# Performance work log

Measured on AMD Instinct MI355X. Metric: run time of the kernel, lower is better.

## Reference

```python
"""Hybrid bidirectional encoder block: parallel short gated convolution (LFM2/Hymba style)
and Conformer convolution module branches, Griffin-style per-channel sigmoid merge, one output
projection, adaLN conditioning, pre-RMSNorm, plain residual, final RMSNorm.

Inputs:  x (BATCH, SEQ, D_MODEL) float32, c (BATCH, D_MODEL) float32, plus parameters.
Output:  (BATCH, SEQ, D_MODEL).
"""
import jax, jax.numpy as jnp
from jax import lax
import numpy as np

D_MODEL = 1024
BATCH = 8
SEQ = 4096
DEPTH = 1

W_A = 1024
W_B = 1024
K_A = 3
K_B = 31
EPS = 1e-6
SPLIT_SIZES = (W_A, W_A, W_A, W_A, W_B, W_B, W_B, D_MODEL, D_MODEL)
D_IN = sum(SPLIT_SIZES)


def rms_norm(x, gain):
    xf = x.astype(jnp.float32)
    y = xf * lax.rsqrt(jnp.mean(xf * xf, axis=-1, keepdims=True) + EPS)
    return (y * gain.astype(jnp.float32)).astype(x.dtype)


def layer_norm(x, gain, bias):
    xf = x.astype(jnp.float32)
    mu = jnp.mean(xf, axis=-1, keepdims=True)
    var = jnp.mean(jnp.square(xf - mu), axis=-1, keepdims=True)
    y = (xf - mu) * lax.rsqrt(var + EPS)
    return (y * gain.astype(jnp.float32) + bias.astype(jnp.float32)).astype(x.dtype)


def depthwise_conv_centred(u, w):
    """u: (B, S, C), w: (K, C) with K odd; zero-padded centred depthwise convolution over S."""
    k, ch = w.shape
    pad = (k - 1) // 2
    return lax.conv_general_dilated(
        u, w[:, None, :].astype(u.dtype), window_strides=(1,), padding=[(pad, pad)],
        dimension_numbers=("NWC", "WIO", "NWC"), feature_group_count=ch)


def split_columns(p):
    idx = np.cumsum(np.array(SPLIT_SIZES))[:-1].tolist()
    return jnp.split(p, idx, axis=-1)


def setup_inputs(seed: int = 0) -> dict:
    key = jax.random.key(seed)
    ks = jax.random.split(key, 20)
    f32 = jnp.float32

    def nrm(k, shape, scale):
        return jax.random.normal(k, shape, f32) * scale

    L, D = DEPTH, D_MODEL
    return {
        "x": nrm(ks[0], (BATCH, SEQ, D), 1.0),
        "c": nrm(ks[1], (BATCH, D), 1.0),
        "norm_gain": 1.0 + nrm(ks[2], (L, D), 0.02),
        "w_ada": nrm(ks[3], (L, D, 3 * D), 0.5 * D ** -0.5),
        "b_ada": nrm(ks[4], (L, 3 * D), 0.02),
        "w_in": nrm(ks[5], (L, D, D_IN), D ** -0.5),
        "b_merge": nrm(ks[6], (L, 2 * D), 0.02),
        "conv_a_w": nrm(ks[7], (L, K_A, W_A), K_A ** -0.5),
        "w_out_a": nrm(ks[8], (L, W_A, D), W_A ** -0.5),
        "conv_b_w": nrm(ks[9], (L, K_B, W_B), K_B ** -0.5),
        "conv_b_bias": nrm(ks[10], (L, W_B), 0.02),
        "ln_b_gain": 1.0 + nrm(ks[11], (L, W_B), 0.02),
        "ln_b_bias": nrm(ks[12], (L, W_B), 0.02),
        "w_out_b": nrm(ks[13], (L, W_B, D), W_B ** -0.5),
        "b_out_b": nrm(ks[14], (L, D), 0.02),
        "w_o": nrm(ks[15], (L, D, D), D ** -0.5),
        "final_gain": 1.0 + nrm(ks[16], (D,), 0.02),
    }


def reference(x, c, norm_gain, w_ada, b_ada, w_in, b_merge, conv_a_w, w_out_a,
              conv_b_w, conv_b_bias, ln_b_gain, ln_b_bias, w_out_b, b_out_b, w_o,
              final_gain):
    c_act = jax.nn.silu(c)
    for l in range(DEPTH):
        mod = c_act @ w_ada[l] + b_ada[l]
        shift, scale, gate = jnp.split(mod, 3, axis=-1)
        h = rms_norm(x, norm_gain[l]) * (1.0 + scale[:, None, :]) + shift[:, None, :]

        proj = h @ w_in[l]
        b_a, c_a, v_a, z_a, a_b, g_b, z_b, m_a, m_b = split_columns(proj)
        bm_a, bm_b = jnp.split(b_merge[l], 2, axis=-1)

        y_a = b_a * depthwise_conv_centred(c_a * v_a, conv_a_w[l])
        y_a = (y_a * jax.nn.silu(z_a)) @ w_out_a[l]

        u_b = a_b * jax.nn.sigmoid(g_b)
        u_b = depthwise_conv_centred(u_b, conv_b_w[l]) + conv_b_bias[l]
        u_b = jax.nn.silu(layer_norm(u_b, ln_b_gain[l], ln_b_bias[l]))
        y_b = (u_b * jax.nn.silu(z_b)) @ w_out_b[l] + b_out_b[l]

        merged = jax.nn.sigmoid(m_a + bm_a) * y_a + jax.nn.sigmoid(m_b + bm_b) * y_b
        x = x + gate[:, None, :] * (merged @ w_o[l])
    return rms_norm(x, final_gain)
```

## Files before the change

kernel.hip:

```cpp
#include <hip/hip_runtime.h>
#include <hip/hip_cooperative_groups.h>
#include <cstdio>
namespace cg = cooperative_groups;

#ifndef N_LAUNCHES
#define N_LAUNCHES 1
#endif

#define LAS __attribute__((address_space(3)))
typedef unsigned short bf16_t;
typedef short bf16x8 __attribute__((ext_vector_type(8)));
typedef float f32x4 __attribute__((ext_vector_type(4)));
typedef unsigned u32x4 __attribute__((ext_vector_type(4)));
typedef unsigned u32x2 __attribute__((ext_vector_type(2)));

constexpr int D = 1024, NBATCH = 8, SEQ = 4096, M = NBATCH * SEQ, DIN = 9216;
constexpr float EPS = 1e-6f;
constexpr int LDS_BYTES = 131072 + 16;

constexpr size_t WS_W1T = 0;
constexpr size_t WS_WAB = WS_W1T + (size_t)DIN * D * 2;
constexpr size_t WS_WOT = WS_WAB + (size_t)2 * D * D * 2;
constexpr size_t WS_MOD = WS_WOT + (size_t)D * D * 2;
constexpr size_t WS_BAR = WS_MOD + 98304;
constexpr size_t WS_ACT = WS_MOD + 131072;
constexpr size_t SLOT = (size_t)M * D * 2;
constexpr size_t WS_END = WS_ACT + 7 * SLOT;

__device__ __forceinline__ float bflo(unsigned u) { return __uint_as_float(u << 16); }
__device__ __forceinline__ float bfhi(unsigned u) { return __uint_as_float(u & 0xffff0000u); }
__device__ __forceinline__ unsigned cvt_pk_bf16(float lo, float hi) { unsigned r; asm("v_cvt_pk_bf16_f32 %0, %1, %2" : "=v"(r) : "v"(lo), "v"(hi)); return r; }
__device__ __forceinline__ float sigm(float x) { return __builtin_amdgcn_rcpf(1.0f + __builtin_amdgcn_exp2f(-1.44269504f * x)); }
__device__ __forceinline__ float silu(float x) { return x * sigm(x); }
__device__ __forceinline__ void unpack8(const u32x4 v, float (&f)[8]) {
    f[0] = bflo(v.x); f[1] = bfhi(v.x); f[2] = bflo(v.y); f[3] = bfhi(v.y); f[4] = bflo(v.z); f[5] = bfhi(v.z); f[6] = bflo(v.w); f[7] = bfhi(v.w);
}
__device__ __forceinline__ u32x4 pack8(const float (&f)[8]) {
    u32x4 o; o.x = cvt_pk_bf16(f[0], f[1]); o.y = cvt_pk_bf16(f[2], f[3]); o.z = cvt_pk_bf16(f[4], f[5]); o.w = cvt_pk_bf16(f[6], f[7]); return o;
}
__device__ __forceinline__ float wave_sum(float v) {
#pragma unroll
    for (int o = 1; o < 64; o <<= 1) v += __shfl_xor(v, o);
    return v;
}
__device__ __forceinline__ float half_sum(float v) {
#pragma unroll
    for (int o = 1; o < 32; o <<= 1) v += __shfl_xor(v, o);
    return v;
}

namespace pg8 {
constexpr int BM = 256, BK = 64, HALF = 128, HTB = HALF * BK * 2, STAGE_BYTES = 8 * HTB, NXCD = 8, WGM = 8;
__host__ __device__ __forceinline__ int lds_byte(int r, int c) { const int st = (r >> 4) * 2 + (c >> 5), rr = r & 15, cc = c & 31, ob = rr * 64 + cc * 2; return st * 1024 + (ob ^ (((ob >> 9) & 1) << 5)); }
__host__ __device__ __forceinline__ void stage_rc(int b, int& R, int& C) { const int st = b / 1024, sb = b % 1024, swz = sb ^ (((sb >> 9) & 1) << 5); R = (st >> 1) * 16 + swz / 64; C = (st & 1) * 32 + (swz % 64) / 2; }
__host__ __device__ __forceinline__ int perm32(int rho) { const int n = rho >> 4, i = rho & 15; return 8 * (i >> 2) + 4 * n + (i & 3); }

struct Unit { int pm, pn; };
struct Gemm { const bf16_t* A; const bf16_t* Bt; int M, N, K; };

struct StaticOrder {
    int nM, nN, nwg, G, c;
    __device__ void init(int M_, int N_, int G_, int c_) { nM = M_ / BM; nN = N_ / BM; nwg = nM * nN; G = G_; c = c_; }
    __device__ bool map(long L, Unit& u) const {
        if (L >= nwg) return false;
        int wgid = (int)L; { const int q = nwg / NXCD, r = nwg % NXCD, xcd = wgid % NXCD, off = wgid / NXCD; wgid = (xcd < r ? xcd * (q + 1) : r * (q + 1) + (xcd - r) * q) + off; }
        const int nig = WGM * nN, gid = wgid / nig, fm = gid * WGM, gsz = (nM - fm) < WGM ? (nM - fm) : WGM;
        u.pm = fm + ((wgid % nig) % gsz); u.pn = (wgid % nig) / gsz; return true;
    }
    __device__ bool next(int i, Unit& u) const { return map((long)i * G + c, u); }
    __device__ __forceinline__ void a_ready(const Unit&) const {}
    __device__ __forceinline__ void done(const Unit&) const {}
};
struct PairOrder : StaticOrder {
    __device__ bool next(int i, Unit& u) const {
        const int j = i >> 1, h = i & 1;
        if (!map((long)j * G + c, u)) return false;
        u.pm += h * nM; u.pn += h * nN; return true;
    }
};

template <class Epi, class Sched, bool ALIGN_EPI = false, bool SP2 = false>
__device__ __forceinline__ void gemm_phase(LAS unsigned char* lds, const Gemm g, const Sched& S, const Epi& E) {
    const int tid = threadIdx.x, wid = __builtin_amdgcn_readfirstlane(tid >> 6), lane = tid & 63, wr = wid >> 2, wc = wid & 3, fr = lane & 15, fq = lane >> 4;
    const int K = g.K, nt = K / BK;
    unsigned voffA[2], voffB[2];
#pragma unroll
    for (int i = 0; i < 2; ++i) { int R, C; stage_rc(tid * 16 + i * 8192, R, C); const int Rb = Epi::PERM ? ((R & ~31) + perm32(R & 31)) : R;
        voffA[i] = (unsigned)(R * K + C) * 2u; voffB[i] = (unsigned)(Rb * K + C) * 2u; }
    const size_t kstep = (size_t)(BK * 2);
    const size_t hstep = (size_t)HALF * K * 2;
    const size_t tstep = 2 * hstep;
    const unsigned ldsw = (unsigned)wid * 1024u;
    const int aoff = lds_byte(wr * 64 + fr, fq * 8), boff = lds_byte(wc * 32 + fr, fq * 8);
#define PG8_SA(b, h) (((b) * 2 + (h)) * HTB)
#define PG8_SB(b, h) ((4 + (b) * 2 + (h)) * HTB)
#define PG8_STAGE(bufoff, gbase, voff) do { _Pragma("unroll") for (int _i = 0; _i < 2; ++_i) \
        __builtin_amdgcn_global_load_lds((const unsigned*)((const char*)(gbase) + (voff)[_i]), (LAS unsigned*)(lds + (bufoff) + ldsw + _i * 8192), 16, 0, 0); } while (0)
#define PG8_LDA(dst, b, h) do { _Pragma("unroll") for (int m = 0; m < 4; ++m) _Pragma("unroll") for (int k = 0; k < 2; ++k) dst[m][k] = *(const LAS bf16x8*)(lds + PG8_SA(b, h) + aoff + m * 2048 + k * 1024); } while (0)
#define PG8_LDB(dst, b, h) do { _Pragma("unroll") for (int n = 0; n < 2; ++n) _Pragma("unroll") for (int k = 0; k < 2; ++k) dst[n][k] = *(const LAS bf16x8*)(lds + PG8_SB(b, h) + boff + n * 2048 + k * 1024); } while (0)
#define PG8_MMA(ai, bj, At, Bt) do { __builtin_amdgcn_s_setprio(1); _Pragma("unroll") for (int m = 0; m < 4; ++m) _Pragma("unroll") for (int n = 0; n < 2; ++n) _Pragma("unroll") for (int k = 0; k < 2; ++k) \
        acc[ai][bj][m][n] = __builtin_amdgcn_mfma_f32_16x16x32_bf16(Bt[n][k], At[m][k], acc[ai][bj][m][n], 0, 0, 0); __builtin_amdgcn_s_setprio(0); } while (0)
#define PG8_WAIT_V(n) asm volatile("s_waitcnt vmcnt(" #n ")" ::: "memory")
#define PG8_WAIT_L(n) asm volatile("s_waitcnt lgkmcnt(" #n ")" ::: "memory")
#define PG8_BAR __builtin_amdgcn_s_barrier()
#define PG8_SCHED __builtin_amdgcn_sched_barrier(0)
    Unit cur, nxt; int ui = 0;
    if (!S.next(0, cur)) return;
    f32x4 acc[2][2][4][2];
#pragma unroll
    for (int a = 0; a < 2; ++a)
#pragma unroll
        for (int b = 0; b < 2; ++b)
#pragma unroll
            for (int m = 0; m < 4; ++m)
#pragma unroll
                for (int n = 0; n < 2; ++n) acc[a][b][m][n] = (f32x4){0.f, 0.f, 0.f, 0.f};
    bf16x8 At[4][2], B0[2][2], B1[2][2];
    const char* cA = (const char*)g.A + (size_t)cur.pm * tstep; const char* cB = (const char*)g.Bt + (size_t)cur.pn * tstep;
    S.a_ready(cur);
    if constexpr (SP2) {
        PG8_STAGE(PG8_SB(0, 0), cB, voffB); PG8_STAGE(PG8_SB(0, 1), cB + hstep, voffB); PG8_STAGE(PG8_SA(0, 0), cA, voffA); PG8_STAGE(PG8_SA(0, 1), cA + hstep, voffA);
        if (wr == 1) PG8_BAR;
        PG8_WAIT_V(2); PG8_BAR;
        PG8_STAGE(PG8_SB(1, 0), cB + kstep, voffB); PG8_STAGE(PG8_SA(1, 0), cA + kstep, voffA); PG8_STAGE(PG8_SB(1, 1), cB + hstep + kstep, voffB);
        PG8_WAIT_V(6); PG8_BAR;
    } else {
        PG8_STAGE(PG8_SB(0, 0), cB, voffB); PG8_STAGE(PG8_SA(0, 0), cA, voffA); PG8_STAGE(PG8_SB(0, 1), cB + hstep, voffB); PG8_STAGE(PG8_SA(0, 1), cA + hstep, voffA);
        if (wr == 1) PG8_BAR;
        PG8_WAIT_V(4); PG8_BAR;
        PG8_STAGE(PG8_SB(1, 0), cB + kstep, voffB); PG8_STAGE(PG8_SA(1, 0), cA + kstep, voffA); PG8_STAGE(PG8_SB(1, 1), cB + hstep + kstep, voffB);
        PG8_WAIT_V(6); PG8_BAR;
    }
    for (;;) {
        const bool has_next = S.next(ui + 1, nxt);
        const char* nA = has_next ? (const char*)g.A + (size_t)nxt.pm * tstep : cA; const char* nB = has_next ? (const char*)g.Bt + (size_t)nxt.pn * tstep : cB;
        for (int t = 0; t < nt; t += 2) {
            const bool last = (t == nt - 2);
            const char* a1 = cA + (size_t)(t + 1) * kstep;
            const char* a2 = last ? nA : cA + (size_t)(t + 2) * kstep; const char* b2 = last ? nB : cB + (size_t)(t + 2) * kstep;
            const char* a3 = a2 + kstep; const char* b3 = b2 + kstep;
            if (last && has_next) S.a_ready(nxt);
            if constexpr (SP2) {
            PG8_LDB(B0, 0, 0); PG8_LDB(B1, 0, 1); PG8_SCHED; PG8_LDA(At, 0, 0); PG8_STAGE(PG8_SA(1, 1), a1 + hstep, voffA);
            PG8_WAIT_V(8); PG8_WAIT_L(0); PG8_BAR; PG8_MMA(0, 0, At, B0); PG8_MMA(0, 1, At, B1); PG8_BAR; PG8_SCHED;
            PG8_LDA(At, 0, 1); PG8_STAGE(PG8_SB(0, 0), b2, voffB); PG8_STAGE(PG8_SB(0, 1), b2 + hstep, voffB); PG8_STAGE(PG8_SA(0, 0), a2, voffA);
            PG8_WAIT_V(8); PG8_WAIT_L(0); PG8_BAR; PG8_MMA(1, 0, At, B0); PG8_MMA(1, 1, At, B1); PG8_BAR; PG8_SCHED;
            PG8_LDB(B0, 1, 0); PG8_LDB(B1, 1, 1); PG8_SCHED; PG8_LDA(At, 1, 0); PG8_STAGE(PG8_SA(0, 1), a2 + hstep, voffA);
            PG8_WAIT_V(8); PG8_WAIT_L(0); PG8_BAR; PG8_MMA(0, 0, At, B0); PG8_MMA(0, 1, At, B1); PG8_BAR; PG8_SCHED;
            PG8_LDA(At, 1, 1); PG8_STAGE(PG8_SB(1, 0), b3, voffB); PG8_STAGE(PG8_SB(1, 1), b3 + hstep, voffB); PG8_STAGE(PG8_SA(1, 0), a3, voffA);
            PG8_WAIT_V(8); PG8_WAIT_L(0); PG8_BAR; PG8_MMA(1, 0, At, B0); PG8_MMA(1, 1, At, B1); PG8_BAR; PG8_SCHED;
            } else {
            PG8_LDB(B0, 0, 0); PG8_SCHED; PG8_LDA(At, 0, 0); PG8_STAGE(PG8_SA(1, 1), a1 + hstep, voffA);
            PG8_WAIT_L(8); PG8_BAR; PG8_WAIT_L(0); PG8_MMA(0, 0, At, B0); PG8_BAR; PG8_SCHED;
            PG8_LDB(B1, 0, 1); PG8_STAGE(PG8_SB(0, 0), b2, voffB);
            PG8_BAR; PG8_WAIT_L(0); PG8_MMA(0, 1, At, B1); PG8_BAR;
            PG8_LDA(At, 0, 1); PG8_STAGE(PG8_SA(0, 0), a2, voffA);
            PG8_BAR; PG8_WAIT_L(0); PG8_MMA(1, 0, At, B0); PG8_BAR; PG8_SCHED;
            PG8_STAGE(PG8_SB(0, 1), b2 + hstep, voffB);
            PG8_WAIT_V(6); PG8_BAR; PG8_MMA(1, 1, At, B1); PG8_BAR;
            PG8_LDB(B0, 1, 0); PG8_SCHED; PG8_LDA(At, 1, 0); PG8_STAGE(PG8_SA(0, 1), a2 + hstep, voffA);
            PG8_WAIT_L(8); PG8_BAR; PG8_WAIT_L(0); PG8_MMA(0, 0, At, B0); PG8_BAR; PG8_SCHED;
            PG8_LDB(B1, 1, 1); PG8_STAGE(PG8_SB(1, 0), b3, voffB);
            PG8_BAR; PG8_WAIT_L(0); PG8_MMA(0, 1, At, B1); PG8_BAR;
            PG8_LDA(At, 1, 1); PG8_STAGE(PG8_SA(1, 0), a3, voffA);
            PG8_BAR; PG8_WAIT_L(0); PG8_MMA(1, 0, At, B0); PG8_BAR; PG8_SCHED;
            PG8_STAGE(PG8_SB(1, 1), b3 + hstep, voffB);
            PG8_WAIT_V(6); PG8_BAR; PG8_MMA(1, 1, At, B1); PG8_BAR;
            }
        }
        if constexpr (ALIGN_EPI) { if (wr == 0) PG8_BAR; }
        E(acc, cur, wr, wc, fr, fq); S.done(cur);
        if (!has_next) break;
#pragma unroll
        for (int a = 0; a < 2; ++a)
#pragma unroll
            for (int b = 0; b < 2; ++b)
#pragma unroll
                for (int m = 0; m < 4; ++m)
#pragma unroll
                    for (int n = 0; n < 2; ++n) acc[a][b][m][n] = (f32x4){0.f, 0.f, 0.f, 0.f};
        cur = nxt; cA = nA; cB = nB; ++ui;
        if constexpr (ALIGN_EPI) { if (wr == 1) PG8_BAR; }
    }
    PG8_WAIT_V(0);
    if constexpr (!ALIGN_EPI) { if (wr == 0) PG8_BAR; }
    PG8_BAR;
#undef PG8_SA
#undef PG8_SB
#undef PG8_STAGE
#undef PG8_LDA
#undef PG8_LDB
#undef PG8_MMA
#undef PG8_WAIT_V
#undef PG8_WAIT_L
#undef PG8_BAR
#undef PG8_SCHED
}
}


struct Epi1 {
    static constexpr bool PERM = true;
    bf16_t* act;
    template <int MODE> __device__ __forceinline__ void pair(const f32x4 (&acc)[2][2][4][2], bf16_t* O, int row0, int col0) const {
#pragma unroll
        for (int ai = 0; ai < 2; ++ai)
#pragma unroll
            for (int m = 0; m < 4; ++m) {
                float r[8];
#pragma unroll
                for (int n = 0; n < 2; ++n)
#pragma unroll
                    for (int j = 0; j < 4; ++j) { const float a = acc[ai][0][m][n][j], b = acc[ai][1][m][n][j];
                        r[4 * n + j] = MODE == 0 ? a * b : (MODE == 1 ? a * silu(b) : a * sigm(b)); }
                *(u32x4*)(O + (size_t)(row0 + ai * 128 + m * 16) * D + col0) = pack8(r);
            }
    }
    template <int MODE> __device__ __forceinline__ void single(const f32x4 (&acc)[2][2][4][2], bf16_t* O, int row0, int col0) const {
#pragma unroll
        for (int bj = 0; bj < 2; ++bj)
#pragma unroll
            for (int ai = 0; ai < 2; ++ai)
#pragma unroll
                for (int m = 0; m < 4; ++m) {
                    float r[8];
#pragma unroll
                    for (int j = 0; j < 4; ++j) { const float v0 = acc[ai][bj][m][0][j], v1 = acc[ai][bj][m][1][j];
                        r[j] = MODE == 0 ? silu(v0) : v0; r[4 + j] = MODE == 0 ? silu(v1) : v1; }
                    *(u32x4*)(O + (size_t)(row0 + ai * 128 + m * 16) * D + col0 + bj * 128) = pack8(r);
                }
    }
    __device__ __forceinline__ void operator()(const f32x4 (&acc)[2][2][4][2], const pg8::Unit& u, int wr, int wc, int fr, int fq) const {
        const int row0 = u.pm * 256 + wr * 64 + fr, tile = u.pn;
        if (tile < 24) {
            const int grp = tile >> 3, col0 = 128 * (tile & 7) + wc * 32 + 8 * fq;
            if (grp == 0) pair<0>(acc, act + 1 * (SLOT / 2), row0, col0);
            else if (grp == 1) pair<1>(acc, act + 2 * (SLOT / 2), row0, col0);
            else pair<2>(acc, act + 4 * (SLOT / 2), row0, col0);
        } else {
            const int t2 = tile - 24, g2 = t2 >> 2, col0 = 256 * (t2 & 3) + wc * 32 + 8 * fq;
            if (g2 == 0) single<0>(acc, act + 3 * (SLOT / 2), row0, col0);
            else single<1>(acc, act + (4 + g2) * (SLOT / 2), row0, col0);
        }
    }
};

struct EpiY {
    static constexpr bool PERM = true;
    bf16_t* Y;
    __device__ __forceinline__ void operator()(const f32x4 (&acc)[2][2][4][2], const pg8::Unit& u, int wr, int wc, int fr, int fq) const {
        const int row0 = u.pm * 256 + wr * 64 + fr, col0 = (u.pn & 3) * 256 + wc * 32 + 8 * fq;
#pragma unroll
        for (int bj = 0; bj < 2; ++bj)
#pragma unroll
            for (int ai = 0; ai < 2; ++ai)
#pragma unroll
                for (int m = 0; m < 4; ++m) {
                    float r[8];
#pragma unroll
                    for (int j = 0; j < 4; ++j) { r[j] = acc[ai][bj][m][0][j]; r[4 + j] = acc[ai][bj][m][1][j]; }
                    *(u32x4*)(Y + (size_t)(row0 + ai * 128 + m * 16) * D + col0 + bj * 128) = pack8(r);
                }
    }
};
__device__ __forceinline__ int w1_srccol(int nc) {
    const int tile = nc >> 8, within = nc & 255;
    if (tile < 24) { const int grp = tile >> 3, half = within >> 7, ch = 128 * (tile & 7) + (within & 127);
        const int split = grp == 0 ? (half ? 2 : 1) : (grp == 1 ? (half ? 3 : 0) : (half ? 5 : 4));
        return split * 1024 + ch; }
    const int t2 = tile - 24;
    return (6 + (t2 >> 2)) * 1024 + 256 * (t2 & 3) + within;
}
__device__ __forceinline__ void transpose_item(const float* W, int ldw, int srccol0, bf16_t* WT, int row0, int k0, LAS float* scr, int lane) {
#pragma unroll 8
    for (int i = 0; i < 32; ++i) { const int kk = 2 * i + (lane >> 5); scr[kk * 33 + (lane & 31)] = W[(size_t)(k0 + kk) * ldw + srccol0 + (lane & 31)]; }
    asm volatile("s_waitcnt lgkmcnt(0)" ::: "memory");
    const int c = lane & 7;
#pragma unroll
    for (int j = 0; j < 4; ++j) { const int n = (lane >> 3) + 8 * j; const LAS float* s = scr + (8 * c) * 33 + n;
        u32x4 o; o.x = cvt_pk_bf16(s[0 * 33], s[1 * 33]); o.y = cvt_pk_bf16(s[2 * 33], s[3 * 33]); o.z = cvt_pk_bf16(s[4 * 33], s[5 * 33]); o.w = cvt_pk_bf16(s[6 * 33], s[7 * 33]);
        *(u32x4*)(WT + (size_t)(row0 + n) * D + k0 + 8 * c) = o; }
    asm volatile("s_waitcnt lgkmcnt(0)" ::: "memory");
}
__device__ __forceinline__ void p0_phase(LAS unsigned char* lds, const float* c, const float* w_ada, const float* b_ada, unsigned char* ws, int G) {
    const int tid = threadIdx.x, lane = tid & 63, wave = tid >> 6;
    float* mod = (float*)(ws + WS_MOD);
    for (int item = blockIdx.x; item < 192; item += G) {
        LAS float* cact = (LAS float*)lds;
        LAS float* red = (LAS float*)(lds + 32768);
        for (int i = tid; i < NBATCH * D; i += 512) cact[i] = silu(c[i]);
        __syncthreads();
        const int col = tid & 15, kg = tid >> 4, j = item * 16 + col;
        float a[8];
#pragma unroll
        for (int b = 0; b < 8; ++b) a[b] = 0.f;
#pragma unroll 8
        for (int kk = 0; kk < 32; ++kk) { const int k = kg * 32 + kk; const float w = w_ada[(size_t)k * (3 * D) + j];
#pragma unroll
            for (int b = 0; b < 8; ++b) a[b] = fmaf(cact[b * D + k], w, a[b]); }
#pragma unroll
        for (int b = 0; b < 8; ++b) red[(b * 16 + col) * 33 + kg] = a[b];
        __syncthreads();
        if (tid < 128) { const int b = tid >> 4, cl = tid & 15; float s = 0.f;
            for (int q = 0; q < 32; ++q) s += red[(b * 16 + cl) * 33 + q];
            mod[b * 3 * D + item * 16 + cl] = s + b_ada[item * 16 + cl]; }
        __syncthreads();
    }
}
__device__ __forceinline__ void p0b_phase(LAS unsigned char* lds, const float* w_in, const float* w_out_a, const float* w_out_b, const float* w_o, unsigned char* ws, int G) {
    const int tid = threadIdx.x, lane = tid & 63, wave = tid >> 6;
    LAS float* scr = (LAS float*)(lds + wave * 8448);
    const int gw = blockIdx.x * 8 + wave, NGW = G * 8;
    bf16_t* W1T = (bf16_t*)(ws + WS_W1T); bf16_t* WAB = (bf16_t*)(ws + WS_WAB); bf16_t* WOT = (bf16_t*)(ws + WS_WOT);
    constexpr int I1 = 16 * (DIN / 32), I2 = 16 * (D / 32);
    for (int it = gw; it < I1 + 3 * I2; it += NGW) {
        int r = it;
        if (r < I1) { const int kb = r / (DIN / 32), nb = r % (DIN / 32); transpose_item(w_in, DIN, w1_srccol(nb * 32), W1T, nb * 32, kb * 64, scr, lane); continue; }
        r -= I1;
        const int which = r / I2; r -= which * I2;
        const int kb = r / (D / 32), nb = r % (D / 32);
        if (which == 0) transpose_item(w_out_a, D, nb * 32, WAB, nb * 32, kb * 64, scr, lane);
        else if (which == 1) transpose_item(w_out_b, D, nb * 32, WAB, D + nb * 32, kb * 64, scr, lane);
        else transpose_item(w_o, D, nb * 32, WOT, nb * 32, kb * 64, scr, lane);
    }
}

__device__ __forceinline__ void p1_phase(const float* x, const float* gain, const float* mod, bf16_t* H, int G) {
    const int lane = threadIdx.x & 63, gw = blockIdx.x * 8 + (threadIdx.x >> 6), NGW = G * 8;
    for (int row0 = gw; row0 < M; row0 += 2 * NGW) {
        f32x4 v[2][4]; float ss[2];
#pragma unroll
        for (int q = 0; q < 2; ++q) { const f32x4* xr = (const f32x4*)(x + (size_t)(row0 + q * NGW) * D) + lane; ss[q] = 0.f;
#pragma unroll
            for (int j = 0; j < 4; ++j) v[q][j] = xr[64 * j]; }
#pragma unroll
        for (int q = 0; q < 2; ++q) {
#pragma unroll
            for (int j = 0; j < 4; ++j) ss[q] += (v[q][j].x * v[q][j].x + v[q][j].y * v[q][j].y) + (v[q][j].z * v[q][j].z + v[q][j].w * v[q][j].w); }
#pragma unroll
        for (int q = 0; q < 2; ++q) { const int row = row0 + q * NGW;
            const float r = rsqrtf(wave_sum(ss[q]) * (1.f / D) + EPS);
            const float* shift = mod + (size_t)(row >> 12) * 3 * D; const float* scale = shift + D;
#pragma unroll
            for (int j = 0; j < 4; ++j) { const int cidx = 4 * lane + 256 * j;
                const f32x4 g = *(const f32x4*)(gain + cidx), sc = *(const f32x4*)(scale + cidx), sh = *(const f32x4*)(shift + cidx);
                const f32x4 h = (v[q][j] * r) * g * (1.0f + sc) + sh;
                u32x2 o; o.x = cvt_pk_bf16(h.x, h.y); o.y = cvt_pk_bf16(h.z, h.w);
                *(u32x2*)(H + (size_t)row * D + cidx) = o; } }
    }
}

__device__ __forceinline__ void p3a_phase(const bf16_t* CV, const bf16_t* BZ, bf16_t* AA, const float* wa, int G) {
    const int gt = blockIdx.x * 512 + threadIdx.x, NT = G * 512;
    for (int item = gt; item < (M / 4) * (D / 8); item += NT) {
        const int tq = item >> 7, cb = (item & 127) * 8, t0 = tq * 4, p0 = t0 & (SEQ - 1);
        float w0[8], w1[8], w2[8];
        { const f32x4 a = *(const f32x4*)(wa + cb), b = *(const f32x4*)(wa + cb + 4), c2 = *(const f32x4*)(wa + D + cb), d = *(const f32x4*)(wa + D + cb + 4),
              e2 = *(const f32x4*)(wa + 2 * D + cb), f = *(const f32x4*)(wa + 2 * D + cb + 4);
#pragma unroll
          for (int e = 0; e < 4; ++e) { w0[e] = a[e]; w0[4 + e] = b[e]; w1[e] = c2[e]; w1[4 + e] = d[e]; w2[e] = e2[e]; w2[4 + e] = f[e]; } }
        u32x4 rows[6], bzr[4];
#pragma unroll
        for (int i = 0; i < 6; ++i) { const int pos = p0 - 1 + i; rows[i] = (u32x4){0u, 0u, 0u, 0u};
            if (pos >= 0 && pos < SEQ) rows[i] = *(const u32x4*)(CV + (size_t)(t0 - 1 + i) * D + cb); }
#pragma unroll
        for (int j = 0; j < 4; ++j) bzr[j] = *(const u32x4*)(BZ + (size_t)(t0 + j) * D + cb);
#pragma unroll
        for (int j = 0; j < 4; ++j) { float a[8], b[8], c[8], bz[8], r[8];
            unpack8(rows[j], a); unpack8(rows[j + 1], b); unpack8(rows[j + 2], c); unpack8(bzr[j], bz);
#pragma unroll
            for (int e = 0; e < 8; ++e) r[e] = bz[e] * (w0[e] * a[e] + w1[e] * b[e] + w2[e] * c[e]);
            *(u32x4*)(AA + (size_t)(t0 + j) * D + cb) = pack8(r); }
    }
}
__device__ __forceinline__ void p3b_phase(LAS unsigned char* lds, const bf16_t* SZ, bf16_t* AB, const bf16_t* U, const float* wb, const float* cbias, const float* lng, const float* lnb, int G) {
    const int tid = threadIdx.x, co = tid & 31, tg = tid >> 5;
    LAS unsigned char* ut = lds;
    LAS unsigned char* wt = lds + 49152;
    for (int tile = blockIdx.x; tile < M / 64; tile += G) {
        const int t0 = tile * 64, p0 = t0 & (SEQ - 1);
        u32x4 pk[4][4];
        float s1[4], s2[4];
#pragma unroll
        for (int j = 0; j < 4; ++j) { s1[j] = 0.f; s2[j] = 0.f; }
#pragma unroll
        for (int ch = 0; ch < 4; ++ch) {
            __syncthreads();
            int c0 = ch * 256; asm volatile("" : "+s"(c0) :: "memory");
            const int cb = c0 + co * 8;
            {   const bf16_t* ug = U + (size_t)(t0 - 15 + tg) * D + c0 + co * 8; LAS unsigned char* ul = ut + tg * 512 + co * 16;
#pragma unroll
                for (int it = 0; it < 6; ++it) { const int r = it * 16 + tg, pos = p0 - 15 + r;
                    if (it < 5 || tg < 14) { u32x4 v = (u32x4){0u, 0u, 0u, 0u};
                        if (pos >= 0 && pos < SEQ) v = *(const u32x4*)(ug + (size_t)it * 16 * D);
                        *(LAS u32x4*)(ul + it * 8192) = v; } }
                const int wv = tid >> 6, cc = tid & 63;
                const float* wg = wb + (size_t)wv * D + c0 + cc * 4; LAS unsigned char* wl = wt + ((wv * 2 + (cc & 1)) * 32 + (cc >> 1)) * 16;
#pragma unroll
                for (int it = 0; it < 4; ++it) { if (it < 3 || wv < 7) *(LAS f32x4*)(wl + it * 8192) = *(const f32x4*)(wg + (size_t)it * 8 * D); } }
            __syncthreads();
            float acc[4][8];
            {   const f32x4 b0 = *(const f32x4*)(cbias + cb), b1 = *(const f32x4*)(cbias + cb + 4);
#pragma unroll
                for (int j = 0; j < 4; ++j)
#pragma unroll
                    for (int e = 0; e < 4; ++e) { acc[j][e] = b0[e]; acc[j][4 + e] = b1[e]; } }
            const LAS unsigned char* ub = ut + (tg * 4) * 512 + co * 16;
            const LAS unsigned char* wp = wt + co * 16;
#pragma unroll 1
            for (int k = 0; k < 30; k += 2) {
                float ur[5][8];
#pragma unroll
                for (int i = 0; i < 5; ++i) unpack8(*(const LAS u32x4*)(ub + (k + i) * 512), ur[i]);
                const f32x4 wa0 = *(const LAS f32x4*)(wp + k * 1024), wa1 = *(const LAS f32x4*)(wp + k * 1024 + 512);
                const f32x4 wb0 = *(const LAS f32x4*)(wp + k * 1024 + 1024), wb1 = *(const LAS f32x4*)(wp + k * 1024 + 1536);
#pragma unroll
                for (int j = 0; j < 4; ++j)
#pragma unroll
                    for (int e = 0; e < 4; ++e) {
                        acc[j][e] = fmaf(wb0[e], ur[j + 1][e], fmaf(wa0[e], ur[j][e], acc[j][e]));
                        acc[j][4 + e] = fmaf(wb1[e], ur[j + 1][4 + e], fmaf(wa1[e], ur[j][4 + e], acc[j][4 + e])); }
            }
            {   float ur[4][8];
#pragma unroll
                for (int i = 0; i < 4; ++i) unpack8(*(const LAS u32x4*)(ub + (30 + i) * 512), ur[i]);
                const f32x4 wa0 = *(const LAS f32x4*)(wp + 30 * 1024), wa1 = *(const LAS f32x4*)(wp + 30 * 1024 + 512);
#pragma unroll
                for (int j = 0; j < 4; ++j)
#pragma unroll
                    for (int e = 0; e < 4; ++e) { acc[j][e] = fmaf(wa0[e], ur[j][e], acc[j][e]); acc[j][4 + e] = fmaf(wa1[e], ur[j][4 + e], acc[j][4 + e]); }
            }
#pragma unroll
            for (int j = 0; j < 4; ++j) {
#pragma unroll
                for (int e = 0; e < 8; ++e) { s1[j] += acc[j][e]; s2[j] = fmaf(acc[j][e], acc[j][e], s2[j]); }
                pk[ch][j] = pack8(acc[j]); }
        }
        float mean[4], rstd[4];
#pragma unroll
        for (int j = 0; j < 4; ++j) { mean[j] = half_sum(s1[j]) * (1.f / D); const float ex2 = half_sum(s2[j]) * (1.f / D);
            rstd[j] = rsqrtf(fmaxf(ex2 - mean[j] * mean[j], 0.f) + EPS); }
#pragma unroll
        for (int ch = 0; ch < 4; ++ch) { int c0 = ch * 256; asm volatile("" : "+s"(c0) :: "memory"); const int cb = c0 + co * 8;
            float g[8], b[8];
            { const f32x4 g0 = *(const f32x4*)(lng + cb), g1 = *(const f32x4*)(lng + cb + 4), b0 = *(const f32x4*)(lnb + cb), b1 = *(const f32x4*)(lnb + cb + 4);
#pragma unroll
              for (int e = 0; e < 4; ++e) { g[e] = g0[e]; g[4 + e] = g1[e]; b[e] = b0[e]; b[4 + e] = b1[e]; } }
#pragma unroll
            for (int j = 0; j < 4; ++j) { const size_t off = (size_t)(t0 + tg * 4 + j) * D + cb;
                float sz[8], v[8], r[8]; unpack8(*(const u32x4*)(SZ + off), sz); unpack8(pk[ch][j], v);
#pragma unroll
                for (int e = 0; e < 8; ++e) { const float y = (v[e] - mean[j]) * rstd[j] * g[e] + b[e]; r[e] = silu(y) * sz[e]; }
                *(u32x4*)(AB + off) = pack8(r); } }
    }
}

__device__ __forceinline__ void merge_phase(const bf16_t* MA, const bf16_t* MB, const bf16_t* YA, const bf16_t* YB, bf16_t* MG, const float* bmerge, const float* bob, int G) {
    const int gt = blockIdx.x * 512 + threadIdx.x, NT = G * 512;
    const int cb = (gt & 127) * 8;
    float ba[8], bb[8], bo[8];
    { const f32x4 a0 = *(const f32x4*)(bmerge + cb), a1 = *(const f32x4*)(bmerge + cb + 4), b0 = *(const f32x4*)(bmerge + D + cb), b1 = *(const f32x4*)(bmerge + D + cb + 4),
          c0 = *(const f32x4*)(bob + cb), c1 = *(const f32x4*)(bob + cb + 4);
#pragma unroll
      for (int e = 0; e < 4; ++e) { ba[e] = a0[e]; ba[4 + e] = a1[e]; bb[e] = b0[e]; bb[4 + e] = b1[e]; bo[e] = c0[e]; bo[4 + e] = c1[e]; } }
    for (size_t i0 = gt; i0 < (size_t)M * D / 8; i0 += 2 * (size_t)NT) {
        u32x4 a[2], b[2], c[2], d[2];
#pragma unroll
        for (int q = 0; q < 2; ++q) { const size_t i = i0 + (size_t)q * NT; a[q] = *(const u32x4*)(MA + i * 8); b[q] = *(const u32x4*)(MB + i * 8); c[q] = *(const u32x4*)(YA + i * 8); d[q] = *(const u32x4*)(YB + i * 8); }
#pragma unroll
        for (int q = 0; q < 2; ++q) { const size_t i = i0 + (size_t)q * NT;
            float ma[8], mb[8], ya[8], yb[8], r[8];
            unpack8(a[q], ma); unpack8(b[q], mb); unpack8(c[q], ya); unpack8(d[q], yb);
#pragma unroll
            for (int e = 0; e < 8; ++e) r[e] = sigm(ma[e] + ba[e]) * ya[e] + sigm(mb[e] + bb[e]) * (yb[e] + bo[e]);
            *(u32x4*)(MG + i * 8) = pack8(r); }
    }
}

__device__ __forceinline__ void p7_phase(float* out, const bf16_t* Y2, const float* x, const float* mod, const float* fgain, int G) {
    const int lane = threadIdx.x & 63, gw = blockIdx.x * 8 + (threadIdx.x >> 6), NGW = G * 8;
    f32x4 g[4];
#pragma unroll
    for (int j = 0; j < 4; ++j) g[j] = *(const f32x4*)(fgain + 4 * lane + 256 * j);
    for (int row0 = gw; row0 < M; row0 += 2 * NGW) {
        f32x4 v[2][4]; u32x2 y[2][4]; float ss[2];
#pragma unroll
        for (int q = 0; q < 2; ++q) { const size_t ro = (size_t)(row0 + q * NGW) * D; const f32x4* xr = (const f32x4*)(x + ro) + lane; const u32x2* yr = (const u32x2*)(Y2 + ro) + lane;
#pragma unroll
            for (int j = 0; j < 4; ++j) { v[q][j] = xr[64 * j]; y[q][j] = yr[64 * j]; } }
#pragma unroll
        for (int q = 0; q < 2; ++q) { const int row = row0 + q * NGW; const f32x4* gt = (const f32x4*)(mod + (size_t)(row >> 12) * 3 * D + 2 * D) + lane; ss[q] = 0.f;
#pragma unroll
            for (int j = 0; j < 4; ++j) { const f32x4 yy = (f32x4){bflo(y[q][j].x), bfhi(y[q][j].x), bflo(y[q][j].y), bfhi(y[q][j].y)};
                v[q][j] = v[q][j] + gt[64 * j] * yy; ss[q] += (v[q][j].x * v[q][j].x + v[q][j].y * v[q][j].y) + (v[q][j].z * v[q][j].z + v[q][j].w * v[q][j].w); } }
#pragma unroll
        for (int q = 0; q < 2; ++q) { f32x4* orow = (f32x4*)(out + (size_t)(row0 + q * NGW) * D) + lane;
            const float r = rsqrtf(wave_sum(ss[q]) * (1.f / D) + EPS);
#pragma unroll
            for (int j = 0; j < 4; ++j) orow[64 * j] = (v[q][j] * r) * g[j]; }
    }
}

#define XB_TMO      128
#define XB_XCNT(j)  (256  + 64 * (j))
#define XB_XSUB(j)  (1280 + 64 * (j))
#define XB_XGEN(j)  (2304 + 64 * (j))
#define XB_TOP      3328
#define XB_TOPGEN   3392
#define XCD_BAR_WORDS 3456
#define XB_SPIN_CAP (1u << 18)
__device__ __forceinline__ unsigned xb_ld(unsigned* p)              { return __hip_atomic_load(p, __ATOMIC_RELAXED, __HIP_MEMORY_SCOPE_AGENT); }
__device__ __forceinline__ unsigned xb_add(unsigned* p, unsigned v) { return __hip_atomic_fetch_add(p, v, __ATOMIC_RELAXED, __HIP_MEMORY_SCOPE_AGENT); }
__device__ __forceinline__ unsigned xb_xcc_id() { return (unsigned)__builtin_amdgcn_s_getreg((3 << 11) | 20) & 0xFu; }
#define XB_SPIN(cond, bar) do { unsigned _sp = 0; while (cond) { __builtin_amdgcn_s_sleep(1); \
    if ((++_sp & 255u) == 0u) { if (xb_ld(&(bar)[XB_TMO])) break; if (_sp > XB_SPIN_CAP) { atomicAdd(&(bar)[XB_TMO], 1u); break; } } } } while (0)
struct XcdBarrier { unsigned* bar; unsigned x; volatile LAS unsigned* st; };
__device__ __forceinline__ XcdBarrier xcd_barrier_post(unsigned* bar, volatile LAS unsigned* st) {
    XcdBarrier b; b.bar = bar; b.x = xb_xcc_id(); b.st = st;
    if (threadIdx.x == 0) (void)xb_add(&bar[XB_XCNT(b.x)], 1u);
    return b;
}
__device__ __forceinline__ void xcd_barrier_complete(unsigned* bar, unsigned x, unsigned& nloc, unsigned& nx) {
    const unsigned G = gridDim.x * gridDim.y * gridDim.z;
    unsigned sum, cnt, mine, sp = 0u;
    for (;;) {
        sum = 0u; cnt = 0u; mine = 0u;
#pragma unroll
        for (unsigned j = 0; j < 16; ++j) { const unsigned c = xb_ld(&bar[XB_XCNT(j)]); sum += c; cnt += (c > 0u) ? 1u : 0u; mine = (j == x) ? c : mine; }
        if (sum == G) break;
        __builtin_amdgcn_s_sleep(1);
        if ((++sp & 255u) == 0u) { if (xb_ld(&bar[XB_TMO])) break; if (sp > XB_SPIN_CAP) { atomicAdd(&bar[XB_TMO], 1u); break; } }
    }
    nloc = mine > 0u ? mine : 1u; nx = cnt > 0u ? cnt : 1u;
}
__device__ __forceinline__ void xcd_barrier(const XcdBarrier& b) {
    asm volatile("s_waitcnt vmcnt(0)" ::: "memory");
    __syncthreads();
    if (threadIdx.x == 0) {
        unsigned* bar = b.bar;
        __builtin_amdgcn_s_waitcnt(0);
        unsigned nloc = b.st[0], nx = b.st[1];
        if (nloc == 0u) { xcd_barrier_complete(bar, b.x, nloc, nx); b.st[0] = nloc; b.st[1] = nx; }
        const unsigned old = xb_add(&bar[XB_XSUB(b.x)], 1u);
        const unsigned gen = old / nloc;
        if (old + 1u == (gen + 1u) * nloc) {
            __builtin_amdgcn_fence(__ATOMIC_RELEASE, "agent");
            asm volatile("s_waitcnt vmcnt(0)" ::: "memory");
            const unsigned og = xb_add(&bar[XB_TOP], 1u);
            const unsigned tg = og / nx;
            if (og + 1u == (tg + 1u) * nx) xb_add(&bar[XB_TOPGEN], 1u);
            else XB_SPIN(xb_ld(&bar[XB_TOPGEN]) == tg, bar);
            __builtin_amdgcn_fence(__ATOMIC_ACQUIRE, "agent");
            xb_add(&bar[XB_XGEN(b.x)], 1u);
            asm volatile("s_waitcnt vmcnt(0)" ::: "memory");
        } else {
            XB_SPIN(xb_ld(&bar[XB_XGEN(b.x)]) == gen, bar);
            __builtin_amdgcn_fence(__ATOMIC_ACQUIRE, "agent");
            asm volatile("s_waitcnt vmcnt(0)" ::: "memory");
        }
    }
    __syncthreads();
}

struct Args { const float* in[17]; float* out; unsigned char* ws; int ph_lo, ph_hi; };

__global__ void __launch_bounds__(512, 2) fwd_kernel(Args a) {
    extern __shared__ __attribute__((aligned(16))) unsigned char shm[];
    LAS unsigned char* lds = (LAS unsigned char*)shm;
    cg::grid_group grid = cg::this_grid();
    const int G = gridDim.x, lo = a.ph_lo, hi = a.ph_hi;
    unsigned char* ws = a.ws;
    bf16_t* act = (bf16_t*)(ws + WS_ACT);
    const float* mod = (const float*)(ws + WS_MOD);
#define IN(k) (lo <= (k) && (k) < hi)
#define SEAM(k) do { if (IN(k) && IN((k) + 1)) { if ((k) == 0) grid.sync(); else xcd_barrier(xbar); } } while (0)
    volatile LAS unsigned* xst = (volatile LAS unsigned*)(lds + 131072);
    if (threadIdx.x < 4) xst[threadIdx.x] = 0u;
    __syncthreads();
    XcdBarrier xbar; xbar.bar = (unsigned*)(ws + WS_BAR); xbar.x = 0; xbar.st = xst;
    if (hi - lo > 1) xbar = xcd_barrier_post((unsigned*)(ws + WS_BAR), xst);
    if (IN(0)) p0_phase(lds, a.in[1], a.in[3], a.in[4], ws, G);
    SEAM(0);
    if (IN(1)) { p0b_phase(lds, a.in[5], a.in[8], a.in[13], a.in[15], ws, G); p1_phase(a.in[0], a.in[2], mod, act, G); }
    SEAM(1);
    if (IN(2)) { pg8::Gemm g{act, (const bf16_t*)(ws + WS_W1T), M, DIN, D}; pg8::StaticOrder S; S.init(M, DIN, G, (int)blockIdx.x);
        Epi1 E{act}; pg8::gemm_phase<Epi1, pg8::StaticOrder, true, true>(lds, g, S, E); }
    SEAM(2);
    if (IN(3)) { p3a_phase(act + 1 * (SLOT / 2), act + 2 * (SLOT / 2), act + 2 * (SLOT / 2), a.in[7], G);
        p3b_phase(lds, act + 3 * (SLOT / 2), act + 3 * (SLOT / 2), act + 4 * (SLOT / 2), a.in[9], a.in[10], a.in[11], a.in[12], G); }
    SEAM(3);
    if (IN(4)) { pg8::Gemm g{act + 2 * (SLOT / 2), (const bf16_t*)(ws + WS_WAB), M, D, D}; pg8::PairOrder S; S.init(M, D, G, (int)blockIdx.x);
        EpiY E{act}; pg8::gemm_phase<EpiY, pg8::PairOrder, true, true>(lds, g, S, E); }
    SEAM(4);
    if (IN(5)) merge_phase(act + 5 * (SLOT / 2), act + 6 * (SLOT / 2), act, act + 1 * (SLOT / 2), act + 4 * (SLOT / 2), a.in[6], a.in[14], G);
    SEAM(5);
    if (IN(6)) { pg8::Gemm g{act + 4 * (SLOT / 2), (const bf16_t*)(ws + WS_WOT), M, D, D}; pg8::StaticOrder S; S.init(M, D, G, (int)blockIdx.x);
        EpiY E{act}; pg8::gemm_phase<EpiY, pg8::StaticOrder, true, true>(lds, g, S, E); }
    SEAM(6);
    if (IN(7)) p7_phase(a.out, act, a.in[0], mod, a.in[16], G);
#undef IN
#undef SEAM
}

extern "C" void kernel_launch(void* const* d_in, const int* in_sizes, int n_in, void* d_out, int out_size, void* d_ws, size_t ws_size, hipStream_t stream) {
    static int grid = 0;
    if (grid == 0) {
        if (n_in != 17 || out_size != M * D || ws_size < WS_END) { fprintf(stderr, "kernel_launch: unexpected shapes (n_in %d out %d ws %zu, need %zu)\n", n_in, out_size, ws_size, (size_t)WS_END); grid = -1; return; }
        int dev = 0, cus = 0, per_cu = 0;
        (void)hipGetDevice(&dev); (void)hipDeviceGetAttribute(&cus, hipDeviceAttributeMultiprocessorCount, dev);
        if (hipFuncSetAttribute((const void*)fwd_kernel, hipFuncAttributeMaxDynamicSharedMemorySize, LDS_BYTES) != hipSuccess) { fprintf(stderr, "kernel_launch: hipFuncSetAttribute failed\n"); grid = -1; return; }
        if (hipOccupancyMaxActiveBlocksPerMultiprocessor(&per_cu, (const void*)fwd_kernel, 512, LDS_BYTES) != hipSuccess || per_cu < 1) { fprintf(stderr, "kernel_launch: occupancy query says %d\n", per_cu); per_cu = 1; }
        (void)hipGetLastError();
        grid = cus;
    }
    if (grid < 0) return;
    Args a{};
    for (int i = 0; i < 17; ++i) a.in[i] = (const float*)d_in[i];
    a.out = (float*)d_out; a.ws = (unsigned char*)d_ws;
#if N_LAUNCHES == 1
    (void)hipMemsetAsync((char*)d_ws + WS_BAR, 0, XCD_BAR_WORDS * 4, stream);
    a.ph_lo = 0; a.ph_hi = 8;
    void* args[] = {&a};
    hipError_t e = hipLaunchCooperativeKernel((const void*)fwd_kernel, dim3(grid), dim3(512), args, LDS_BYTES, stream);
    if (e != hipSuccess) fprintf(stderr, "cooperative launch failed: %s (grid %d)\n", hipGetErrorString(e), grid);
#else
    for (int ph = 0; ph < 8; ++ph) { a.ph_lo = ph; a.ph_hi = ph + 1; hipLaunchKernelGGL(fwd_kernel, dim3(grid), dim3(512), LDS_BYTES, stream, a); }
#endif
}
```

Measured before the change: 1.036 ms.

## Fuse branch merge into paired out-projection GEMM tiles, drop a grid barrier

The paired y_a/y_b output-projection GEMM now runs one tile pair at a time, and each workgroup applies the sigmoid-gated merge to its own 256x256 tile right after computing both halves. This removes the separate merge phase and one inter-phase barrier. The merge reads YA/YB while they are likely still in cache instead of in a full-tensor sweep. In exchange, each GEMM call now covers only two units, which may cost prologue/pipelining overlap across tiles, and an extra __syncthreads is added per pair.

```diff
diff --git a/kernel.hip b/kernel.hip
--- a/kernel.hip
+++ b/kernel.hip
@@ -79,6 +79,14 @@
     }
 };
 
+struct PairOrder1 : StaticOrder {
+    int base;
+    __device__ bool next(int i, Unit& u) const {
+        if (i >= 2) return false;
+        if (!map((long)base * G + c, u)) return false;
+        u.pm += i * nM; u.pn += i * nN; return true;
+    }
+};
 template <class Epi, class Sched, bool ALIGN_EPI = false, bool SP2 = false>
 __device__ __forceinline__ void gemm_phase(LAS unsigned char* lds, const Gemm g, const Sched& S, const Epi& E) {
     const int tid = threadIdx.x, wid = __builtin_amdgcn_readfirstlane(tid >> 6), lane = tid & 63, wr = wid >> 2, wc = wid & 3, fr = lane & 15, fq = lane >> 4;
@@ -477,6 +485,28 @@
     }
 }
 
+__device__ __forceinline__ void merge_tile(const bf16_t* MA, const bf16_t* MB, const bf16_t* YA, const bf16_t* YB, bf16_t* MG, const float* bmerge, const float* bob, int pm, int pn) {
+    const int tid = threadIdx.x, oc = tid & 31, r0 = tid >> 5, cb = pn * 256 + oc * 8;
+    float ba[8], bb[8], bo[8];
+    { const f32x4 a0 = *(const f32x4*)(bmerge + cb), a1 = *(const f32x4*)(bmerge + cb + 4), b0 = *(const f32x4*)(bmerge + D + cb), b1 = *(const f32x4*)(bmerge + D + cb + 4),
+          c0 = *(const f32x4*)(bob + cb), c1 = *(const f32x4*)(bob + cb + 4);
+#pragma unroll
+      for (int e = 0; e < 4; ++e) { ba[e] = a0[e]; ba[4 + e] = a1[e]; bb[e] = b0[e]; bb[4 + e] = b1[e]; bo[e] = c0[e]; bo[4 + e] = c1[e]; } }
+#pragma unroll 1
+    for (int q0 = 0; q0 < 16; q0 += 2) {
+        u32x4 a[2], b[2], c[2], d[2];
+#pragma unroll
+        for (int q = 0; q < 2; ++q) { const size_t i = (size_t)(pm * 256 + r0 + 16 * (q0 + q)) * D + cb; a[q] = *(const u32x4*)(MA + i); b[q] = *(const u32x4*)(MB + i); c[q] = *(const u32x4*)(YA + i); d[q] = *(const u32x4*)(YB + i); }
+#pragma unroll
+        for (int q = 0; q < 2; ++q) { const size_t i = (size_t)(pm * 256 + r0 + 16 * (q0 + q)) * D + cb;
+            float ma[8], mb[8], ya[8], yb[8], r[8];
+            unpack8(a[q], ma); unpack8(b[q], mb); unpack8(c[q], ya); unpack8(d[q], yb);
+#pragma unroll
+            for (int e = 0; e < 8; ++e) r[e] = sigm(ma[e] + ba[e]) * ya[e] + sigm(mb[e] + bb[e]) * (yb[e] + bo[e]);
+            *(u32x4*)(MG + i) = pack8(r); }
+    }
+}
+
 __device__ __forceinline__ void p7_phase(float* out, const bf16_t* Y2, const float* x, const float* mod, const float* fgain, int G) {
     const int lane = threadIdx.x & 63, gw = blockIdx.x * 8 + (threadIdx.x >> 6), NGW = G * 8;
     f32x4 g[4];
@@ -589,15 +619,17 @@
     if (IN(3)) { p3a_phase(act + 1 * (SLOT / 2), act + 2 * (SLOT / 2), act + 2 * (SLOT / 2), a.in[7], G);
         p3b_phase(lds, act + 3 * (SLOT / 2), act + 3 * (SLOT / 2), act + 4 * (SLOT / 2), a.in[9], a.in[10], a.in[11], a.in[12], G); }
     SEAM(3);
-    if (IN(4)) { pg8::Gemm g{act + 2 * (SLOT / 2), (const bf16_t*)(ws + WS_WAB), M, D, D}; pg8::PairOrder S; S.init(M, D, G, (int)blockIdx.x);
-        EpiY E{act}; pg8::gemm_phase<EpiY, pg8::PairOrder, true, true>(lds, g, S, E); }
+    if (IN(4)) { pg8::Gemm g{act + 2 * (SLOT / 2), (const bf16_t*)(ws + WS_WAB), M, D, D}; EpiY E{act};
+        for (int j = 0; ; ++j) { pg8::PairOrder1 S; S.init(M, D, G, (int)blockIdx.x); S.base = j; pg8::Unit u;
+            if (!S.next(0, u)) break;
+            pg8::gemm_phase<EpiY, pg8::PairOrder1, true, true>(lds, g, S, E);
+            merge_tile(act + 5 * (SLOT / 2), act + 6 * (SLOT / 2), act, act + 1 * (SLOT / 2), act + 4 * (SLOT / 2), a.in[6], a.in[14], u.pm, u.pn);
+            __syncthreads(); } }
     SEAM(4);
-    if (IN(5)) merge_phase(act + 5 * (SLOT / 2), act + 6 * (SLOT / 2), act, act + 1 * (SLOT / 2), act + 4 * (SLOT / 2), a.in[6], a.in[14], G);
+    if (IN(5)) { pg8::Gemm g{act + 4 * (SLOT / 2), (const bf16_t*)(ws + WS_WOT), M, D, D}; pg8::StaticOrder S; S.init(M, D, G, (int)blockIdx.x);
+        EpiY E{act}; pg8::gemm_phase<EpiY, pg8::StaticOrder, true, true>(lds, g, S, E); }
     SEAM(5);
-    if (IN(6)) { pg8::Gemm g{act + 4 * (SLOT / 2), (const bf16_t*)(ws + WS_WOT), M, D, D}; pg8::StaticOrder S; S.init(M, D, G, (int)blockIdx.x);
-        EpiY E{act}; pg8::gemm_phase<EpiY, pg8::StaticOrder, true, true>(lds, g, S, E); }
-    SEAM(6);
-    if (IN(7)) p7_phase(a.out, act, a.in[0], mod, a.in[16], G);
+    if (IN(6)) p7_phase(a.out, act, a.in[0], mod, a.in[16], G);
 #undef IN
 #undef SEAM
 }
@@ -619,11 +651,11 @@
     a.out = (float*)d_out; a.ws = (unsigned char*)d_ws;
 #if N_LAUNCHES == 1
     (void)hipMemsetAsync((char*)d_ws + WS_BAR, 0, XCD_BAR_WORDS * 4, stream);
-    a.ph_lo = 0; a.ph_hi = 8;
+    a.ph_lo = 0; a.ph_hi = 7;
     void* args[] = {&a};
     hipError_t e = hipLaunchCooperativeKernel((const void*)fwd_kernel, dim3(grid), dim3(512), args, LDS_BYTES, stream);
     if (e != hipSuccess) fprintf(stderr, "cooperative launch failed: %s (grid %d)\n", hipGetErrorString(e), grid);
 #else
-    for (int ph = 0; ph < 8; ++ph) { a.ph_lo = ph; a.ph_hi = ph + 1; hipLaunchKernelGGL(fwd_kernel, dim3(grid), dim3(512), LDS_BYTES, stream, a); }
+    for (int ph = 0; ph < 7; ++ph) { a.ph_lo = ph; a.ph_hi = ph + 1; hipLaunchKernelGGL(fwd_kernel, dim3(grid), dim3(512), LDS_BYTES, stream, a); }
 #endif
 }
```

Result: no change. 1.018 ms (-1.8%).
